# Optimization experiments

Measured on AMD Instinct MI355X. Metric: run time of the kernel, lower is better.

Reference implementation:

```python
"""One inference step of a 2-layer interleaved hybrid decoder trunk (short gated conv / multi-scale pooling).

Layer i uses token mixer (i mod 2): even layers = LFM2-style short gated convolution,
odd layers = PoolFormer-style multi-scale causal pooling. Every layer is followed by a dense
SwiGLU FFN. Pre-RMSNorm before every sub-layer, plain residual adds, one final RMSNorm.
16 learned meta tokens are prepended to prompt sequences (positions 0..15) and dropped from y_prompt.

Inputs:
  x_prompt   (BATCH, SEQ, D_MODEL)              new prompt sequences (tokens at positions 16..SEQ+15)
  x_sample   (DEC_BATCH, DEC_SEQ, D_MODEL)      new tokens at positions PAST_LEN..PAST_LEN+DEC_SEQ-1
  state_conv (N_CONV_LAYERS, DEC_BATCH, 2, D_MODEL)   last 2 gated conv inputs C*v per conv layer
  state_pool (N_POOL_LAYERS, DEC_BATCH, 15, D_MODEL)  last 15 normalised pooling inputs per pool layer
  weights (see setup_inputs)
Outputs (tuple):
  y_prompt        (BATCH, SEQ, D_MODEL)
  y_sample        (DEC_BATCH, DEC_SEQ, D_MODEL)
  new_conv_prompt (N_CONV_LAYERS, BATCH, 2, D_MODEL)
  new_pool_prompt (N_POOL_LAYERS, BATCH, 15, D_MODEL)
  new_conv_sample (N_CONV_LAYERS, DEC_BATCH, 2, D_MODEL)
  new_pool_sample (N_POOL_LAYERS, DEC_BATCH, 15, D_MODEL)
(Assumes DEPTH >= 2 so both mixer types occur.)
"""
import jax, jax.numpy as jnp
from jax import lax

D_MODEL = 2048
BATCH = 4
SEQ = 2048
DEPTH = 2
DEC_BATCH = 128
DEC_SEQ = 8
PAST_LEN = 16384

N_META = 16
CONV_WIDTH = 3
CONV_HIST = CONV_WIDTH - 1
POOL_WINDOWS = (2, 4, 8, 16)
N_POOL_GROUPS = len(POOL_WINDOWS)
POOL_GROUP_DIM = D_MODEL // N_POOL_GROUPS
POOL_HIST = max(POOL_WINDOWS) - 1
D_FF = ((8 * D_MODEL + 3 * 256 - 1) // (3 * 256)) * 256
N_CONV_LAYERS = (DEPTH + 1) // 2
N_POOL_LAYERS = DEPTH // 2
EPS = 1e-6


def rmsnorm(x, g):
    xf = x.astype(jnp.float32)
    y = xf * lax.rsqrt(jnp.mean(xf * xf, axis=-1, keepdims=True) + EPS)
    return (y * g.astype(jnp.float32)).astype(x.dtype)


def conv_mixer(h, hist, w_in, w_dw, w_out):
    T = h.shape[1]
    bcv = h @ w_in
    b, c, v = jnp.split(bcv, 3, axis=-1)
    u = c * v
    u_full = jnp.concatenate([hist.astype(u.dtype), u], axis=1)
    conv = sum(w_dw[k] * u_full[:, k:k + T] for k in range(CONV_WIDTH))
    y = (b * conv) @ w_out
    return y, u_full[:, -CONV_HIST:]


def pool_mixer(h, hist, t0, w_pool, scale):
    B, T, D = h.shape
    u = jnp.concatenate([hist.astype(h.dtype), h], axis=1)
    cs = jnp.cumsum(u.astype(jnp.float32), axis=1)
    cs = jnp.concatenate([jnp.zeros((B, 1, D), jnp.float32), cs], axis=1)
    end = cs[:, POOL_HIST + 1:POOL_HIST + 1 + T]
    start = jnp.concatenate(
        [cs[:, POOL_HIST + 1 - w:POOL_HIST + 1 - w + T, g * POOL_GROUP_DIM:(g + 1) * POOL_GROUP_DIM]
         for g, w in enumerate(POOL_WINDOWS)], axis=-1)
    win = jnp.repeat(jnp.asarray(POOL_WINDOWS, jnp.float32), POOL_GROUP_DIM)
    pos = (t0 + jnp.arange(T, dtype=jnp.int32)).astype(jnp.float32)
    count = jnp.minimum(win[None, :], pos[:, None] + 1.0)
    p = ((end - start) / count - h.astype(jnp.float32)).astype(h.dtype)
    pg = p.reshape(B, T, N_POOL_GROUPS, POOL_GROUP_DIM)
    out = jnp.einsum('btgc,gcd->btgd', pg, w_pool).reshape(B, T, D)
    return out * scale, u[:, -POOL_HIST:]


def swiglu(h, w_gu, w_down):
    g, u = jnp.split(h @ w_gu, 2, axis=-1)
    return (jax.nn.silu(g) * u) @ w_down


def trunk(x, conv_states, pool_states, t0, norm_mix, norm_ffn, norm_final,
          conv_w_in, conv_w_dw, conv_w_out, pool_w, pool_scale, ffn_w_gate_up, ffn_w_down):
    h = x
    new_conv, new_pool = [], []
    for i in range(DEPTH):
        n = rmsnorm(h, norm_mix[i])
        j = i // 2
        if i % 2 == 0:
            y, s = conv_mixer(n, conv_states[j], conv_w_in[j], conv_w_dw[j], conv_w_out[j])
            new_conv.append(s)
        else:
            y, s = pool_mixer(n, pool_states[j], t0, pool_w[j], pool_scale[j])
            new_pool.append(s)
        h = h + y
        h = h + swiglu(rmsnorm(h, norm_ffn[i]), ffn_w_gate_up[i], ffn_w_down[i])
    return rmsnorm(h, norm_final), jnp.stack(new_conv), jnp.stack(new_pool)


def setup_inputs(seed: int = 0) -> dict:
    key = jax.random.key(seed)
    ks = jax.random.split(key, 16)
    f32 = jnp.float32
    D, F = D_MODEL, D_FF
    nrm = lambda k, s, sc: jax.random.normal(k, s, f32) * sc
    return {
        "x_prompt": nrm(ks[0], (BATCH, SEQ, D), 1.0),
        "x_sample": nrm(ks[1], (DEC_BATCH, DEC_SEQ, D), 1.0),
        "state_conv": nrm(ks[2], (N_CONV_LAYERS, DEC_BATCH, CONV_HIST, D), 1.0),
        "state_pool": nrm(ks[3], (N_POOL_LAYERS, DEC_BATCH, POOL_HIST, D), 1.0),
        "meta_tokens": nrm(ks[4], (N_META, D), 1.0),
        "norm_mix": 1.0 + nrm(ks[5], (DEPTH, D), 0.05),
        "norm_ffn": 1.0 + nrm(ks[6], (DEPTH, D), 0.05),
        "norm_final": 1.0 + nrm(ks[7], (D,), 0.05),
        "conv_w_in": nrm(ks[8], (N_CONV_LAYERS, D, 3 * D), D ** -0.5),
        "conv_w_dw": nrm(ks[9], (N_CONV_LAYERS, CONV_WIDTH, D), CONV_WIDTH ** -0.5),
        "conv_w_out": nrm(ks[10], (N_CONV_LAYERS, D, D), D ** -0.5),
        "pool_w": nrm(ks[11], (N_POOL_LAYERS, N_POOL_GROUPS, POOL_GROUP_DIM, POOL_GROUP_DIM), POOL_GROUP_DIM ** -0.5),
        "pool_scale": 1.0 + nrm(ks[12], (N_POOL_LAYERS, D), 0.1),
        "ffn_w_gate_up": nrm(ks[13], (DEPTH, D, 2 * F), D ** -0.5),
        "ffn_w_down": nrm(ks[14], (DEPTH, F, D), F ** -0.5),
    }


def reference(x_prompt, x_sample, state_conv, state_pool, meta_tokens, norm_mix, norm_ffn, norm_final,
              conv_w_in, conv_w_dw, conv_w_out, pool_w, pool_scale, ffn_w_gate_up, ffn_w_down):
    weights = (norm_mix, norm_ffn, norm_final, conv_w_in, conv_w_dw, conv_w_out,
               pool_w, pool_scale, ffn_w_gate_up, ffn_w_down)
    B = x_prompt.shape[0]
    meta = jnp.broadcast_to(meta_tokens.astype(x_prompt.dtype)[None], (B, N_META, D_MODEL))
    xp = jnp.concatenate([meta, x_prompt], axis=1)
    zc = jnp.zeros((N_CONV_LAYERS, B, CONV_HIST, D_MODEL), x_prompt.dtype)
    zp = jnp.zeros((N_POOL_LAYERS, B, POOL_HIST, D_MODEL), x_prompt.dtype)
    yp, new_conv_prompt, new_pool_prompt = trunk(xp, zc, zp, 0, *weights)
    y_prompt = yp[:, N_META:]
    y_sample, new_conv_sample, new_pool_sample = trunk(x_sample, state_conv, state_pool, PAST_LEN, *weights)
    return (y_prompt, y_sample, new_conv_prompt, new_pool_prompt, new_conv_sample, new_pool_sample)
```

## Files before the change

kernel.hip:

```cpp
#include <hip/hip_runtime.h>
#include <hip/hip_cooperative_groups.h>
#include <cstdio>
#include <cstdint>
namespace cg = cooperative_groups;

namespace pg8 {
#define PG8_LAS __attribute__((address_space(3)))
typedef unsigned short bf16_t;
typedef short bf16x8 __attribute__((ext_vector_type(8)));
typedef float f32x4 __attribute__((ext_vector_type(4)));
typedef unsigned u32x4 __attribute__((ext_vector_type(4)));
constexpr int BM = 256, BK = 64, HALF = 128, HTB = HALF * BK * 2  , STAGE_BYTES = 8 * HTB, NXCD = 8, WGM = 8;

__host__ __device__ __forceinline__ int lds_byte(int r, int c) { const int st = (r >> 4) * 2 + (c >> 5), rr = r & 15, cc = c & 31, ob = rr * 64 + cc * 2; return st * 1024 + (ob ^ (((ob >> 9) & 1) << 5)); }
__host__ __device__ __forceinline__ void stage_rc(int b, int& R, int& C) { const int st = b / 1024, sb = b % 1024, swz = sb ^ (((sb >> 9) & 1) << 5); R = (st >> 1) * 16 + swz / 64; C = (st & 1) * 32 + (swz % 64) / 2; }
__host__ __device__ __forceinline__ int perm32(int rho) { const int n = rho >> 4, i = rho & 15; return 8 * (i >> 2) + 4 * n + (i & 3); }

struct Unit { int pm, pn; };
struct Gemm { const bf16_t* A; const bf16_t* Bt; int lda, K, grp; };

struct StaticOrder {
    int nM, nN, nwg, G, c;
    __host__ __device__ void init(int nM_, int nN_, int G_, int c_) { nM = nM_; nN = nN_; nwg = nM * nN; G = G_; c = c_; }
    __host__ __device__ bool next(int i, Unit& u) const {
        const long L = (long)i * G + c; if (L >= nwg) return false;
        int wgid = (int)L; { const int q = nwg / NXCD, r = nwg % NXCD, xcd = wgid % NXCD, off = wgid / NXCD; wgid = (xcd < r ? xcd * (q + 1) : r * (q + 1) + (xcd - r) * q) + off; }
        const int nig = WGM * nN, gid = wgid / nig, fm = gid * WGM, gsz = (nM - fm) < WGM ? (nM - fm) : WGM;
        u.pm = fm + ((wgid % nig) % gsz); u.pn = (wgid % nig) / gsz; return true;
    }
};

__device__ __forceinline__ unsigned cvt_pk_bf16(float lo, float hi) { unsigned r; asm volatile("v_cvt_pk_bf16_f32 %0, %1, %2" : "=v"(r) : "v"(lo), "v"(hi)); return r; }

constexpr int DM = 2048, DFF = 5632, NSS = 32;

__device__ __forceinline__ float row_rs(const float* SS, int row, int fq) {
    const f32x4 p0 = *(const f32x4*)(SS + (size_t)row * NSS + fq * 8), p1 = *(const f32x4*)(SS + (size_t)row * NSS + fq * 8 + 4);
    float s = ((p0[0] + p0[1]) + (p0[2] + p0[3])) + ((p1[0] + p1[1]) + (p1[2] + p1[3]));
    s += __shfl_xor(s, 16); s += __shfl_xor(s, 32);
    return 1.0f / sqrtf(s * (1.0f / DM) + 1e-6f);
}

struct EpiConvIn {
    static constexpr bool PERM = true;
    bf16_t* Bb; bf16_t* Uu;
    __device__ __forceinline__ void operator()(const f32x4 (&acc)[2][2][4][2], const Unit& u, int wr, int wc, int fr, int fq) const {
        const int row0 = u.pm * BM + wr * 64 + fr;
        if (u.pn < 8) {
            const int col0 = u.pn * BM + wc * 32 + 8 * fq;
#pragma unroll
            for (int ai = 0; ai < 2; ++ai)
#pragma unroll
                for (int m = 0; m < 4; ++m) { bf16_t* rowp = Bb + (size_t)(row0 + ai * HALF + m * 16) * DM + col0;
#pragma unroll
                    for (int bj = 0; bj < 2; ++bj) { const f32x4 v0 = acc[ai][bj][m][0], v1 = acc[ai][bj][m][1];
                        u32x4 w; w.x = cvt_pk_bf16(v0[0], v0[1]); w.y = cvt_pk_bf16(v0[2], v0[3]); w.z = cvt_pk_bf16(v1[0], v1[1]); w.w = cvt_pk_bf16(v1[2], v1[3]);
                        *(u32x4*)(rowp + bj * HALF) = w; } }
        } else {
            const int col0 = (u.pn - 8) * HALF + wc * 32 + 8 * fq;
#pragma unroll
            for (int ai = 0; ai < 2; ++ai)
#pragma unroll
                for (int m = 0; m < 4; ++m) { bf16_t* rowp = Uu + (size_t)(row0 + ai * HALF + m * 16) * DM + col0;
                    const f32x4 v0 = acc[ai][0][m][0] * acc[ai][1][m][0], v1 = acc[ai][0][m][1] * acc[ai][1][m][1];
                    u32x4 w; w.x = cvt_pk_bf16(v0[0], v0[1]); w.y = cvt_pk_bf16(v0[2], v0[3]); w.z = cvt_pk_bf16(v1[0], v1[1]); w.w = cvt_pk_bf16(v1[2], v1[3]);
                    *(u32x4*)rowp = w; }
        }
    }
};
__device__ __forceinline__ float silu_mul(float g, float u) { return g * __builtin_amdgcn_rcpf(1.0f + __expf(-g)) * u; }
struct EpiGateUp {
    static constexpr bool PERM = true;
    bf16_t* Act; const float* SS;
    __device__ __forceinline__ void operator()(const f32x4 (&acc)[2][2][4][2], const Unit& u, int wr, int wc, int fr, int fq) const {
        const int row0 = u.pm * BM + wr * 64 + fr, col0 = u.pn * HALF + wc * 32 + 8 * fq;
#pragma unroll
        for (int ai = 0; ai < 2; ++ai)
#pragma unroll
            for (int m = 0; m < 4; ++m) { const int row = row0 + ai * HALF + m * 16; const float rs = row_rs(SS, row, fq);
                f32x4 a0, a1;
#pragma unroll
                for (int j = 0; j < 4; ++j) { a0[j] = silu_mul(acc[ai][0][m][0][j] * rs, acc[ai][1][m][0][j] * rs); a1[j] = silu_mul(acc[ai][0][m][1][j] * rs, acc[ai][1][m][1][j] * rs); }
                u32x4 w; w.x = cvt_pk_bf16(a0[0], a0[1]); w.y = cvt_pk_bf16(a0[2], a0[3]); w.z = cvt_pk_bf16(a1[0], a1[1]); w.w = cvt_pk_bf16(a1[2], a1[3]);
                *(u32x4*)(Act + (size_t)row * DFF + col0) = w; }
    }
};
template <bool HAS_SCALE, bool HAS_OUT> struct EpiRes {
    static constexpr bool PERM = true;
    float* H; const float* cscale; const float* gvec; bf16_t* Xo; float* SS;
    __device__ __forceinline__ void operator()(const f32x4 (&acc)[2][2][4][2], const Unit& u, int wr, int wc, int fr, int fq) const {
        const int row0 = u.pm * BM + wr * 64 + fr, col0 = u.pn * BM + wc * 32 + 8 * fq;
        f32x4 cs[2][2], gv[2][2];
#pragma unroll
        for (int bj = 0; bj < 2; ++bj)
#pragma unroll
            for (int n = 0; n < 2; ++n) { cs[bj][n] = HAS_SCALE ? *(const f32x4*)(cscale + col0 + bj * HALF + 4 * n) : (f32x4){1.f, 1.f, 1.f, 1.f};
                                          gv[bj][n] = HAS_OUT ? *(const f32x4*)(gvec + col0 + bj * HALF + 4 * n) : (f32x4){1.f, 1.f, 1.f, 1.f}; }
#pragma unroll
        for (int ai = 0; ai < 2; ++ai)
#pragma unroll
            for (int m = 0; m < 4; ++m) { const int row = row0 + ai * HALF + m * 16; float* hp = H + (size_t)row * DM + col0; float ssq = 0.f;
#pragma unroll
                for (int bj = 0; bj < 2; ++bj) { f32x4 h0 = *(const f32x4*)(hp + bj * HALF), h1 = *(const f32x4*)(hp + bj * HALF + 4);
                    if (HAS_SCALE) { h0 += acc[ai][bj][m][0] * cs[bj][0]; h1 += acc[ai][bj][m][1] * cs[bj][1]; } else { h0 += acc[ai][bj][m][0]; h1 += acc[ai][bj][m][1]; }
                    *(f32x4*)(hp + bj * HALF) = h0; *(f32x4*)(hp + bj * HALF + 4) = h1;
                    ssq += ((h0[0] * h0[0] + h0[1] * h0[1]) + (h0[2] * h0[2] + h0[3] * h0[3])) + ((h1[0] * h1[0] + h1[1] * h1[1]) + (h1[2] * h1[2] + h1[3] * h1[3]));
                    if (HAS_OUT) { const f32x4 g0 = h0 * gv[bj][0], g1 = h1 * gv[bj][1];
                        u32x4 w; w.x = cvt_pk_bf16(g0[0], g0[1]); w.y = cvt_pk_bf16(g0[2], g0[3]); w.z = cvt_pk_bf16(g1[0], g1[1]); w.w = cvt_pk_bf16(g1[2], g1[3]);
                        *(u32x4*)(Xo + (size_t)row * DM + col0 + bj * HALF) = w; } }
                ssq += __shfl_xor(ssq, 16); ssq += __shfl_xor(ssq, 32);
                if (fq == 0) SS[(size_t)row * NSS + u.pn * 4 + wc] = ssq;
                asm volatile("" ::: "memory"); }
    }
};

template <class Epi, class Sched, bool ALIGN_EPI = false, bool SP2 = false>
__device__ __forceinline__ void gemm_phase(PG8_LAS unsigned char* lds, const Gemm g, const Sched& S, const Epi& E) {
    const int tid = threadIdx.x, wid = __builtin_amdgcn_readfirstlane(tid >> 6), lane = tid & 63, wr = wid >> 2, wc = wid & 3, fr = lane & 15, fq = lane >> 4;
    const int K = g.K, nt = K / BK, lda = g.lda;
    unsigned voffA[2], voffB[2];
#pragma unroll
    for (int i = 0; i < 2; ++i) { int R, C; stage_rc(tid * 16 + i * 8192, R, C); const int Rb = Epi::PERM ? ((R & ~31) + perm32(R & 31)) : R;
        voffA[i] = (unsigned)(R * lda + C) * 2u; voffB[i] = (unsigned)(Rb * K + C) * 2u; }
    const size_t kstep = (size_t)(BK * 2);
    const size_t hstepA = (size_t)HALF * lda * 2, hstepB = (size_t)HALF * K * 2;
    const size_t tstepA = 2 * hstepA, tstepB = 2 * hstepB;
    const unsigned ldsw = (unsigned)wid * 1024u;
    const int aoff = lds_byte(wr * 64 + fr, fq * 8), boff = lds_byte(wc * 32 + fr, fq * 8);
#define PG8_SA(b, h) (((b) * 2 + (h)) * HTB)
#define PG8_SB(b, h) ((4 + (b) * 2 + (h)) * HTB)
#define PG8_STAGE(bufoff, gbase, voff) do { _Pragma("unroll") for (int _i = 0; _i < 2; ++_i) \
        __builtin_amdgcn_global_load_lds((const unsigned*)((const char*)(gbase) + (voff)[_i]), (PG8_LAS unsigned*)(lds + (bufoff) + ldsw + _i * 8192), 16, 0, 0); } while (0)
#define PG8_LDA(dst, b, h) do { _Pragma("unroll") for (int m = 0; m < 4; ++m) _Pragma("unroll") for (int k = 0; k < 2; ++k) dst[m][k] = *(const PG8_LAS bf16x8*)(lds + PG8_SA(b, h) + aoff + m * 2048 + k * 1024); } while (0)
#define PG8_LDB(dst, b, h) do { _Pragma("unroll") for (int n = 0; n < 2; ++n) _Pragma("unroll") for (int k = 0; k < 2; ++k) dst[n][k] = *(const PG8_LAS bf16x8*)(lds + PG8_SB(b, h) + boff + n * 2048 + k * 1024); } while (0)
#define PG8_MMA(ai, bj, At, Bt) do { __builtin_amdgcn_s_setprio(1); _Pragma("unroll") for (int m = 0; m < 4; ++m) _Pragma("unroll") for (int n = 0; n < 2; ++n) _Pragma("unroll") for (int k = 0; k < 2; ++k) \
        acc[ai][bj][m][n] = __builtin_amdgcn_mfma_f32_16x16x32_bf16(Bt[n][k], At[m][k], acc[ai][bj][m][n], 0, 0, 0); __builtin_amdgcn_s_setprio(0); } while (0)
#define PG8_WAIT_V(n) asm volatile("s_waitcnt vmcnt(" #n ")" ::: "memory")
#define PG8_WAIT_L(n) asm volatile("s_waitcnt lgkmcnt(" #n ")" ::: "memory")
#define PG8_BAR __builtin_amdgcn_s_barrier()
#define PG8_SCHED __builtin_amdgcn_sched_barrier(0)
#define PG8_AOFF(u_) ((size_t)(u_).pm * tstepA + (g.grp ? (size_t)((u_).pn / g.grp) * (size_t)K * 2 : (size_t)0))
    Unit cur, nxt; int ui = 0;
    if (!S.next(0, cur)) return;
    f32x4 acc[2][2][4][2];
#pragma unroll
    for (int a = 0; a < 2; ++a)
#pragma unroll
        for (int b = 0; b < 2; ++b)
#pragma unroll
            for (int m = 0; m < 4; ++m)
#pragma unroll
                for (int n = 0; n < 2; ++n) acc[a][b][m][n] = (f32x4){0.f, 0.f, 0.f, 0.f};
    bf16x8 At[4][2], B0[2][2], B1[2][2];
    const char* cA = (const char*)g.A + PG8_AOFF(cur); const char* cB = (const char*)g.Bt + (size_t)cur.pn * tstepB;
    if constexpr (SP2) {
        PG8_STAGE(PG8_SB(0, 0), cB, voffB); PG8_STAGE(PG8_SB(0, 1), cB + hstepB, voffB); PG8_STAGE(PG8_SA(0, 0), cA, voffA); PG8_STAGE(PG8_SA(0, 1), cA + hstepA, voffA);
        if (wr == 1) PG8_BAR;
        PG8_WAIT_V(2); PG8_BAR;
        PG8_STAGE(PG8_SB(1, 0), cB + kstep, voffB); PG8_STAGE(PG8_SA(1, 0), cA + kstep, voffA); PG8_STAGE(PG8_SB(1, 1), cB + hstepB + kstep, voffB);
        PG8_WAIT_V(6); PG8_BAR;
    } else {
        PG8_STAGE(PG8_SB(0, 0), cB, voffB); PG8_STAGE(PG8_SA(0, 0), cA, voffA); PG8_STAGE(PG8_SB(0, 1), cB + hstepB, voffB); PG8_STAGE(PG8_SA(0, 1), cA + hstepA, voffA);
        if (wr == 1) PG8_BAR;
        PG8_WAIT_V(4); PG8_BAR;
        PG8_STAGE(PG8_SB(1, 0), cB + kstep, voffB); PG8_STAGE(PG8_SA(1, 0), cA + kstep, voffA); PG8_STAGE(PG8_SB(1, 1), cB + hstepB + kstep, voffB);
        PG8_WAIT_V(6); PG8_BAR;
    }
    for (;;) {
        const bool has_next = S.next(ui + 1, nxt);
        const char* nA = has_next ? (const char*)g.A + PG8_AOFF(nxt) : cA; const char* nB = has_next ? (const char*)g.Bt + (size_t)nxt.pn * tstepB : cB;
        for (int t = 0; t < nt; t += 2) {
            const bool last = (t == nt - 2);
            const char* a1 = cA + (size_t)(t + 1) * kstep;
            const char* a2 = last ? nA : cA + (size_t)(t + 2) * kstep; const char* b2 = last ? nB : cB + (size_t)(t + 2) * kstep;
            const char* a3 = a2 + kstep; const char* b3 = b2 + kstep;
            if constexpr (SP2) {
            PG8_LDB(B0, 0, 0); PG8_LDB(B1, 0, 1); PG8_SCHED; PG8_LDA(At, 0, 0); PG8_STAGE(PG8_SA(1, 1), a1 + hstepA, voffA);
            PG8_WAIT_V(8); PG8_WAIT_L(0); PG8_BAR; PG8_MMA(0, 0, At, B0); PG8_MMA(0, 1, At, B1); PG8_BAR; PG8_SCHED;
            PG8_LDA(At, 0, 1); PG8_STAGE(PG8_SB(0, 0), b2, voffB); PG8_STAGE(PG8_SB(0, 1), b2 + hstepB, voffB); PG8_STAGE(PG8_SA(0, 0), a2, voffA);
            PG8_WAIT_V(8); PG8_WAIT_L(0); PG8_BAR; PG8_MMA(1, 0, At, B0); PG8_MMA(1, 1, At, B1); PG8_BAR; PG8_SCHED;
            PG8_LDB(B0, 1, 0); PG8_LDB(B1, 1, 1); PG8_SCHED; PG8_LDA(At, 1, 0); PG8_STAGE(PG8_SA(0, 1), a2 + hstepA, voffA);
            PG8_WAIT_V(8); PG8_WAIT_L(0); PG8_BAR; PG8_MMA(0, 0, At, B0); PG8_MMA(0, 1, At, B1); PG8_BAR; PG8_SCHED;
            PG8_LDA(At, 1, 1); PG8_STAGE(PG8_SB(1, 0), b3, voffB); PG8_STAGE(PG8_SB(1, 1), b3 + hstepB, voffB); PG8_STAGE(PG8_SA(1, 0), a3, voffA);
            PG8_WAIT_V(8); PG8_WAIT_L(0); PG8_BAR; PG8_MMA(1, 0, At, B0); PG8_MMA(1, 1, At, B1); PG8_BAR; PG8_SCHED;
            } else {
            PG8_LDB(B0, 0, 0); PG8_SCHED; PG8_LDA(At, 0, 0); PG8_STAGE(PG8_SA(1, 1), a1 + hstepA, voffA);
            PG8_WAIT_L(8); PG8_BAR; PG8_WAIT_L(0); PG8_MMA(0, 0, At, B0); PG8_BAR; PG8_SCHED;
            PG8_LDB(B1, 0, 1); PG8_STAGE(PG8_SB(0, 0), b2, voffB);
            PG8_BAR; PG8_WAIT_L(0); PG8_MMA(0, 1, At, B1); PG8_BAR;
            PG8_LDA(At, 0, 1); PG8_STAGE(PG8_SA(0, 0), a2, voffA);
            PG8_BAR; PG8_WAIT_L(0); PG8_MMA(1, 0, At, B0); PG8_BAR; PG8_SCHED;
            PG8_STAGE(PG8_SB(0, 1), b2 + hstepB, voffB);
            PG8_WAIT_V(6); PG8_BAR; PG8_MMA(1, 1, At, B1); PG8_BAR;
            PG8_LDB(B0, 1, 0); PG8_SCHED; PG8_LDA(At, 1, 0); PG8_STAGE(PG8_SA(0, 1), a2 + hstepA, voffA);
            PG8_WAIT_L(8); PG8_BAR; PG8_WAIT_L(0); PG8_MMA(0, 0, At, B0); PG8_BAR; PG8_SCHED;
            PG8_LDB(B1, 1, 1); PG8_STAGE(PG8_SB(1, 0), b3, voffB);
            PG8_BAR; PG8_WAIT_L(0); PG8_MMA(0, 1, At, B1); PG8_BAR;
            PG8_LDA(At, 1, 1); PG8_STAGE(PG8_SA(1, 0), a3, voffA);
            PG8_BAR; PG8_WAIT_L(0); PG8_MMA(1, 0, At, B0); PG8_BAR; PG8_SCHED;
            PG8_STAGE(PG8_SB(1, 1), b3 + hstepB, voffB);
            PG8_WAIT_V(6); PG8_BAR; PG8_MMA(1, 1, At, B1); PG8_BAR;
            }
        }
        if constexpr (ALIGN_EPI) { if (wr == 0) PG8_BAR; }
        E(acc, cur, wr, wc, fr, fq);
        if (!has_next) break;
#pragma unroll
        for (int a = 0; a < 2; ++a)
#pragma unroll
            for (int b = 0; b < 2; ++b)
#pragma unroll
                for (int m = 0; m < 4; ++m)
#pragma unroll
                    for (int n = 0; n < 2; ++n) acc[a][b][m][n] = (f32x4){0.f, 0.f, 0.f, 0.f};
        cur = nxt; cA = nA; cB = nB; ++ui;
        if constexpr (ALIGN_EPI) { if (wr == 1) PG8_BAR; }
    }
    PG8_WAIT_V(0);
    if constexpr (!ALIGN_EPI) { if (wr == 0) PG8_BAR; }
    PG8_BAR;
#undef PG8_AOFF
#undef PG8_SA
#undef PG8_SB
#undef PG8_STAGE
#undef PG8_LDA
#undef PG8_LDB
#undef PG8_MMA
#undef PG8_WAIT_V
#undef PG8_WAIT_L
#undef PG8_BAR
#undef PG8_SCHED
}
}

#ifndef PG8_SP2
#define PG8_SP2 true
#endif
#ifndef PG8_ALIGN
#define PG8_ALIGN true
#endif

constexpr int NWAVES = 8;
constexpr int D = 2048, FF = 5632, BATCH = 4, SEQ = 2048, NMETA = 16, TP = SEQ + NMETA  , DEC_B = 128, DEC_T = 8;
constexpr int MPROMPT = BATCH * TP  , MSAMPLE = DEC_B * DEC_T  , MREAL = MPROMPT + MSAMPLE  , MP = 9472  , NMT = MP / 256;
constexpr int PHIST = 15, NSS = pg8::NSS;
constexpr float EPS = 1e-6f;
static_assert(MP % 256 == 0 && MP >= MREAL, "row padding");
constexpr size_t O_YP = 0, O_YS = O_YP + (size_t)BATCH * SEQ * D, O_NCP = O_YS + (size_t)MSAMPLE * D, O_NPP = O_NCP + (size_t)BATCH * 2 * D,
                 O_NCS = O_NPP + (size_t)BATCH * PHIST * D, O_NPS = O_NCS + (size_t)DEC_B * 2 * D, O_END = O_NPS + (size_t)DEC_B * PHIST * D;
constexpr size_t MiB = 1u << 20;
constexpr size_t WS_WIN = 0;
constexpr size_t WS_WOUT = 24 * MiB;
constexpr size_t WS_WPOOL = 32 * MiB;
constexpr size_t WS_WGU = 34 * MiB;
constexpr size_t WS_WDN = 122 * MiB;
constexpr size_t WS_XA = 166 * MiB, WS_XB = 203 * MiB;
constexpr size_t WS_BB = 240 * MiB, WS_UU = 277 * MiB;
constexpr size_t WS_H = 314 * MiB;
constexpr size_t WS_ACT = 388 * MiB;
constexpr size_t WS_SS = 490 * MiB;
constexpr size_t WS_END = 492 * MiB;
static_assert((size_t)MP * D * 2 <= 37 * MiB && (size_t)MP * D * 4 <= 74 * MiB && (size_t)MP * FF * 2 <= 102 * MiB, "ws map");
constexpr int LDS_BYTES = 147456;

#define GAS __attribute__((address_space(1)))
#define LAS __attribute__((address_space(3)))
typedef unsigned short bf16;
typedef unsigned v4u __attribute__((ext_vector_type(4)));
typedef unsigned v2u __attribute__((ext_vector_type(2)));
typedef float f32x4 __attribute__((ext_vector_type(4)));
#define LDS_WAIT() asm volatile("s_waitcnt lgkmcnt(0)" ::: "memory")
__device__ __forceinline__ unsigned f2bf(float f) { unsigned u = __builtin_bit_cast(unsigned, f); return (u + 0x7fffu + ((u >> 16) & 1u)) >> 16; }
__device__ __forceinline__ unsigned pk2(float lo, float hi) { return f2bf(lo) | (f2bf(hi) << 16); }
__device__ __forceinline__ float bf_lo(unsigned w) { return __builtin_bit_cast(float, w << 16); }
__device__ __forceinline__ float bf_hi(unsigned w) { return __builtin_bit_cast(float, w & 0xffff0000u); }
__device__ __forceinline__ float wave_sum(float v) {
#pragma unroll
    for (int o = 1; o < 64; o <<= 1) v += __shfl_xor(v, o);
    return v;
}

struct Args {
    const float *x_prompt, *x_sample, *state_conv, *state_pool, *meta, *norm_mix, *norm_ffn, *norm_final, *w_in, *w_dw, *w_out, *pool_w, *pool_scale, *w_gu, *w_dn;
    float* out; unsigned char* ws;
};

__device__ __forceinline__ void p0_transpose_item(const float* W, int K, int N, bf16* WT, int drow0, LAS float* scr, int k0, int n0, int lane) {
#pragma unroll 8
    for (int i = 0; i < 32; ++i) { const int kk = 2 * i + (lane >> 5); scr[kk * 33 + (lane & 31)] = W[(size_t)(k0 + kk) * N + n0 + (lane & 31)]; }
    LDS_WAIT(); asm volatile("" ::: "memory");
    const int c = lane & 7;
#pragma unroll
    for (int j = 0; j < 4; ++j) { const int n = (lane >> 3) + 8 * j; const LAS float* s = scr + (8 * c) * 33 + n;
        v4u o; o.x = pk2(s[0 * 33], s[1 * 33]); o.y = pk2(s[2 * 33], s[3 * 33]); o.z = pk2(s[4 * 33], s[5 * 33]); o.w = pk2(s[6 * 33], s[7 * 33]);
        *(GAS v4u*)(WT + (size_t)(drow0 + n) * K + k0 + 8 * c) = o; }
    LDS_WAIT(); asm volatile("" ::: "memory");
}
__device__ __forceinline__ int pair_row(int n0, int NH) { const int s = n0 >= NH ? 1 : 0, j = n0 - s * NH; return (j >> 7) * 256 + s * 128 + (j & 127); }

__device__ __forceinline__ const float* x_row(const Args& a, int r) {
    if (r < MPROMPT) { const int b = r / TP, t = r - b * TP; return t < NMETA ? a.meta + (size_t)t * D : a.x_prompt + ((size_t)b * SEQ + (t - NMETA)) * D; }
    if (r < MREAL) return a.x_sample + (size_t)(r - MPROMPT) * D;
    return nullptr;
}

__global__ void __launch_bounds__(NWAVES * 64, 2) fwd_mega(Args a) {
    extern __shared__ __attribute__((aligned(16))) unsigned char lds_raw[];
    cg::grid_group grid = cg::this_grid();
    LAS unsigned char* lds = (LAS unsigned char*)lds_raw;
    const int tid = threadIdx.x, lane = tid & 63, wave = __builtin_amdgcn_readfirstlane(tid >> 6);
    const int G = gridDim.x; const int bx = blockIdx.x;
    const int vcu = (G % 8 == 0) ? (bx % 8) * (G / 8) + bx / 8 : bx;
    const int gw = vcu * NWAVES + wave, NGW = G * NWAVES;
    unsigned char* ws = a.ws;
    bf16* Win_t = (bf16*)(ws + WS_WIN); bf16* Wout_t = (bf16*)(ws + WS_WOUT); bf16* Wpool_t = (bf16*)(ws + WS_WPOOL);
    bf16* Wgu_t = (bf16*)(ws + WS_WGU); bf16* Wdn_t = (bf16*)(ws + WS_WDN);
    bf16* XA = (bf16*)(ws + WS_XA); bf16* XB = (bf16*)(ws + WS_XB); bf16* BB = (bf16*)(ws + WS_BB); bf16* UU = (bf16*)(ws + WS_UU);
    float* H = (float*)(ws + WS_H); bf16* ACT = (bf16*)(ws + WS_ACT); float* SS = (float*)(ws + WS_SS);

    {
        LAS float* scr = (LAS float*)(lds + wave * 16384);
        constexpr int I_IN = (D / 64) * (3 * D / 32), I_OUT = (D / 64) * (D / 32), I_GU = (D / 64) * (2 * FF / 32), I_DN = (FF / 64) * (D / 32), I_PL = 4 * (512 / 64) * (512 / 32);
        constexpr int NITEMS = I_IN + I_OUT + 2 * I_GU + 2 * I_DN + I_PL;
        for (int it = gw; it < NITEMS; it += NGW) {
            int r = it;
            if (r < I_IN) { const int nblk = 3 * D / 32, k0 = 64 * (r / nblk), n0 = 32 * (r % nblk);
                const int drow = n0 < D ? n0 : D + pair_row(n0 - D, D);
                p0_transpose_item(a.w_in, D, 3 * D, Win_t, drow, scr, k0, n0, lane); continue; } r -= I_IN;
            if (r < I_OUT) { const int nblk = D / 32, k0 = 64 * (r / nblk), n0 = 32 * (r % nblk);
                p0_transpose_item(a.w_out, D, D, Wout_t, n0, scr, k0, n0, lane); continue; } r -= I_OUT;
            if (r < 2 * I_GU) { const int l = r / I_GU; r -= l * I_GU; const int nblk = 2 * FF / 32, k0 = 64 * (r / nblk), n0 = 32 * (r % nblk);
                p0_transpose_item(a.w_gu + (size_t)l * D * 2 * FF, D, 2 * FF, Wgu_t + (size_t)l * 2 * FF * D, pair_row(n0, FF), scr, k0, n0, lane); continue; } r -= 2 * I_GU;
            if (r < 2 * I_DN) { const int l = r / I_DN; r -= l * I_DN; const int nblk = D / 32, k0 = 64 * (r / nblk), n0 = 32 * (r % nblk);
                p0_transpose_item(a.w_dn + (size_t)l * FF * D, FF, D, Wdn_t + (size_t)l * D * FF, n0, scr, k0, n0, lane); continue; } r -= 2 * I_DN;
            { const int gq = r / 128; r -= gq * 128; const int nblk = 512 / 32, k0 = 64 * (r / nblk), n0 = 32 * (r % nblk);
                p0_transpose_item(a.pool_w + (size_t)gq * 512 * 512, 512, 512, Wpool_t + (size_t)gq * 512 * 512, n0, scr, k0, n0, lane); }
        }
        for (int r = gw; r < MP; r += NGW) {
            const float* xr = x_row(a, r);
            GAS f32x4* hrow = (GAS f32x4*)(H + (size_t)r * D) + lane; GAS v2u* orow = (GAS v2u*)(XA + (size_t)r * D) + lane;
            f32x4 v[8]; float s = 0.f;
#pragma unroll
            for (int j = 0; j < 8; ++j) { v[j] = xr ? ((const GAS f32x4*)xr)[lane + 64 * j] : (f32x4){0.f, 0.f, 0.f, 0.f}; s += (v[j][0] * v[j][0] + v[j][1] * v[j][1]) + (v[j][2] * v[j][2] + v[j][3] * v[j][3]); }
            const float rs = 1.0f / sqrtf(wave_sum(s) * (1.0f / D) + EPS);
#pragma unroll
            for (int j = 0; j < 8; ++j) { const f32x4 gm = ((const GAS f32x4*)a.norm_mix)[lane + 64 * j]; const f32x4 o = v[j] * rs * gm;
                hrow[64 * j] = v[j]; v2u w; w.x = pk2(o[0], o[1]); w.y = pk2(o[2], o[3]); orow[64 * j] = w; }
        }
    }
    grid.sync();

    {
        pg8::Gemm g{XA, Win_t, D, D, 0}; pg8::StaticOrder S; S.init(NMT, 3 * D / 256, G, bx);
        pg8::EpiConvIn E{BB, UU};
        pg8::gemm_phase<pg8::EpiConvIn, pg8::StaticOrder, PG8_ALIGN, PG8_SP2>(lds, g, S, E);
    }
    grid.sync();

    for (int r = gw; r < MREAL; r += NGW) {
        const bool smp = r >= MPROMPT; const int rr = smp ? r - MPROMPT : r; const int b = smp ? rr / DEC_T : rr / TP; const int t = smp ? rr - b * DEC_T : rr - b * TP; const int T = smp ? DEC_T : TP;
        const float* hist = a.state_conv + (size_t)b * 2 * D;
#pragma unroll
        for (int j = 0; j < 4; ++j) {
            const int c = j * 512 + lane * 8;
            const v4u bb = *(const GAS v4u*)(BB + (size_t)r * D + c), u0 = *(const GAS v4u*)(UU + (size_t)r * D + c);
            float u0f[8], u1f[8], u2f[8], bf[8];
#pragma unroll
            for (int q = 0; q < 4; ++q) { u0f[2 * q] = bf_lo(u0[q]); u0f[2 * q + 1] = bf_hi(u0[q]); bf[2 * q] = bf_lo(bb[q]); bf[2 * q + 1] = bf_hi(bb[q]); }
            if (t >= 1) { const v4u w = *(const GAS v4u*)(UU + (size_t)(r - 1) * D + c);
#pragma unroll
                for (int q = 0; q < 4; ++q) { u1f[2 * q] = bf_lo(w[q]); u1f[2 * q + 1] = bf_hi(w[q]); } }
            else if (smp) { const f32x4 h0 = *(const GAS f32x4*)(hist + D + c), h1 = *(const GAS f32x4*)(hist + D + c + 4);
#pragma unroll
                for (int q = 0; q < 4; ++q) { u1f[q] = h0[q]; u1f[4 + q] = h1[q]; } }
            else {
#pragma unroll
                for (int q = 0; q < 8; ++q) u1f[q] = 0.f; }
            if (t >= 2) { const v4u w = *(const GAS v4u*)(UU + (size_t)(r - 2) * D + c);
#pragma unroll
                for (int q = 0; q < 4; ++q) { u2f[2 * q] = bf_lo(w[q]); u2f[2 * q + 1] = bf_hi(w[q]); } }
            else if (smp) { const f32x4 h0 = *(const GAS f32x4*)(hist + (size_t)t * D + c), h1 = *(const GAS f32x4*)(hist + (size_t)t * D + c + 4);
#pragma unroll
                for (int q = 0; q < 4; ++q) { u2f[q] = h0[q]; u2f[4 + q] = h1[q]; } }
            else {
#pragma unroll
                for (int q = 0; q < 8; ++q) u2f[q] = 0.f; }
            float o[8];
#pragma unroll
            for (int h = 0; h < 2; ++h) { const f32x4 w0 = *(const GAS f32x4*)(a.w_dw + c + 4 * h), w1 = *(const GAS f32x4*)(a.w_dw + D + c + 4 * h), w2 = *(const GAS f32x4*)(a.w_dw + 2 * D + c + 4 * h);
#pragma unroll
                for (int q = 0; q < 4; ++q) { const int e = 4 * h + q; o[e] = bf[e] * (w0[q] * u2f[e] + w1[q] * u1f[e] + w2[q] * u0f[e]); } }
            v4u w; w.x = pk2(o[0], o[1]); w.y = pk2(o[2], o[3]); w.z = pk2(o[4], o[5]); w.w = pk2(o[6], o[7]);
            *(GAS v4u*)(XB + (size_t)r * D + c) = w;
            if (t >= T - 2) { float* dst = a.out + (smp ? O_NCS : O_NCP) + ((size_t)b * 2 + (t - (T - 2))) * D + c;
                *(GAS f32x4*)dst = (f32x4){u0f[0], u0f[1], u0f[2], u0f[3]}; *(GAS f32x4*)(dst + 4) = (f32x4){u0f[4], u0f[5], u0f[6], u0f[7]}; }
        }
    }
    grid.sync();

    {
        pg8::Gemm g{XB, Wout_t, D, D, 0}; pg8::StaticOrder S; S.init(NMT, D / 256, G, bx);
        pg8::EpiRes<false, true> E{H, nullptr, a.norm_ffn, XA, SS};
        pg8::gemm_phase<pg8::EpiRes<false, true>, pg8::StaticOrder, PG8_ALIGN, PG8_SP2>(lds, g, S, E);
    }
    grid.sync();

    {
        pg8::Gemm g{XA, Wgu_t, D, D, 0}; pg8::StaticOrder S; S.init(NMT, 2 * FF / 256, G, bx);
        pg8::EpiGateUp E{ACT, SS};
        pg8::gemm_phase<pg8::EpiGateUp, pg8::StaticOrder, PG8_ALIGN, PG8_SP2>(lds, g, S, E);
    }
    grid.sync();

    {
        pg8::Gemm g{ACT, Wdn_t, FF, FF, 0}; pg8::StaticOrder S; S.init(NMT, D / 256, G, bx);
        pg8::EpiRes<false, false> E{H, nullptr, nullptr, nullptr, SS};
        pg8::gemm_phase<pg8::EpiRes<false, false>, pg8::StaticOrder, PG8_ALIGN, PG8_SP2>(lds, g, S, E);
    }
    grid.sync();

    {
        constexpr int CH = 8;
        constexpr int NCH_P = TP / CH  , ITEMS_P = BATCH * NCH_P * 8, ITEMS = ITEMS_P + DEC_B * 8;
        static_assert(TP % CH == 0 && DEC_T == CH, "pool chunking");
        for (int it = gw; it < ITEMS; it += NGW) {
            const int cs = it & 7, seq_chunk = it >> 3;
            const bool smp = it >= ITEMS_P;
            const int b = smp ? seq_chunk - BATCH * NCH_P : seq_chunk / NCH_P, t0 = smp ? 0 : (seq_chunk - b * NCH_P) * CH;
            const int base = smp ? MPROMPT + b * DEC_T : b * TP;
            const int c0 = cs * 256 + lane * 4, gi = cs >> 1, W = 2 << gi;
            const float* hist = a.state_pool + (size_t)b * PHIST * D;
            float rsv = 0.f;
            { const int t = t0 - 15 + lane; if (lane < CH + 15 && t >= 0) { const float* p = SS + (size_t)(base + t) * NSS; float s = 0.f;
#pragma unroll
                for (int q = 0; q < 8; ++q) { const f32x4 v = *(const GAS f32x4*)(p + 4 * q); s += (v[0] + v[1]) + (v[2] + v[3]); }
                rsv = 1.0f / sqrtf(s * (1.0f / D) + EPS); } }
            const f32x4 gm = *(const GAS f32x4*)(a.norm_mix + D + c0);
            f32x4 nv[CH + 15];
#pragma unroll
            for (int i = 0; i < CH + 15; ++i) { const int t = t0 - 15 + i; f32x4 v = (f32x4){0.f, 0.f, 0.f, 0.f};
                const float rsi = __shfl(rsv, i);
                if (i >= 16 - W) {
                    if (t >= 0) v = *(const GAS f32x4*)(H + (size_t)(base + t) * D + c0) * gm * rsi;
                    else if (smp) v = *(const GAS f32x4*)(hist + (size_t)(t + PHIST) * D + c0); }
                nv[i] = v; }
            f32x4 S4 = (f32x4){0.f, 0.f, 0.f, 0.f};
#pragma unroll
            for (int i = 0; i < 15; ++i) if (i >= 16 - W) S4 += nv[i];
#pragma unroll
            for (int k = 0; k < CH; ++k) { const int t = t0 + k; const f32x4 nt = nv[15 + k]; S4 += nt;
                const float cnt = smp ? (float)W : fminf((float)W, (float)(t + 1));
                const f32x4 p = S4 / cnt - nt;
                v2u w; w.x = pk2(p[0], p[1]); w.y = pk2(p[2], p[3]); *(GAS v2u*)(XB + (size_t)(base + t) * D + c0) = w;
                f32x4 old = nv[k];
                if (W == 8) old = nv[k + 8]; else if (W == 4) old = nv[k + 12]; else if (W == 2) old = nv[k + 14];
                S4 -= old;
                if (smp) *(GAS f32x4*)(a.out + O_NPS + ((size_t)b * PHIST + 7 + t) * D + c0) = nt;
                else if (t >= TP - PHIST) *(GAS f32x4*)(a.out + O_NPP + ((size_t)b * PHIST + (t - (TP - PHIST))) * D + c0) = nt; }
            if (smp) {
#pragma unroll
                for (int k = 0; k < 7; ++k) *(GAS f32x4*)(a.out + O_NPS + ((size_t)b * PHIST + k) * D + c0) = *(const GAS f32x4*)(hist + (size_t)(k + 8) * D + c0); }
        }
    }
    grid.sync();

    {
        pg8::Gemm g{XB, Wpool_t, D, 512, 2}; pg8::StaticOrder S; S.init(NMT, D / 256, G, bx);
        pg8::EpiRes<true, true> E{H, a.pool_scale, a.norm_ffn + D, XA, SS};
        pg8::gemm_phase<pg8::EpiRes<true, true>, pg8::StaticOrder, PG8_ALIGN, PG8_SP2>(lds, g, S, E);
    }
    grid.sync();

    {
        pg8::Gemm g{XA, Wgu_t + (size_t)2 * FF * D, D, D, 0}; pg8::StaticOrder S; S.init(NMT, 2 * FF / 256, G, bx);
        pg8::EpiGateUp E{ACT, SS};
        pg8::gemm_phase<pg8::EpiGateUp, pg8::StaticOrder, PG8_ALIGN, PG8_SP2>(lds, g, S, E);
    }
    grid.sync();

    {
        pg8::Gemm g{ACT, Wdn_t + (size_t)D * FF, FF, FF, 0}; pg8::StaticOrder S; S.init(NMT, D / 256, G, bx);
        pg8::EpiRes<false, false> E{H, nullptr, nullptr, nullptr, SS};
        pg8::gemm_phase<pg8::EpiRes<false, false>, pg8::StaticOrder, PG8_ALIGN, PG8_SP2>(lds, g, S, E);
    }
    grid.sync();

    for (int r = gw; r < MREAL; r += NGW) {
        float* dst;
        if (r < MPROMPT) { const int b = r / TP, t = r - b * TP; if (t < NMETA) continue; dst = a.out + O_YP + ((size_t)b * SEQ + (t - NMETA)) * D; }
        else dst = a.out + O_YS + (size_t)(r - MPROMPT) * D;
        float s = 0.f; { const float v = lane < NSS ? SS[(size_t)r * NSS + lane] : 0.f; s = wave_sum(v); }
        const float rs = 1.0f / sqrtf(s * (1.0f / D) + EPS);
        const GAS f32x4* hrow = (const GAS f32x4*)(H + (size_t)r * D) + lane;
        f32x4 v[8];
#pragma unroll
        for (int j = 0; j < 8; ++j) v[j] = hrow[64 * j];
#pragma unroll
        for (int j = 0; j < 8; ++j) { const f32x4 gm = ((const GAS f32x4*)a.norm_final)[lane + 64 * j]; ((GAS f32x4*)dst)[lane + 64 * j] = v[j] * rs * gm; }
    }
}

extern "C" void kernel_launch(void* const* d_in, const int* in_sizes, int n_in, void* d_out, int out_size, void* d_ws, size_t ws_size, hipStream_t stream) {
    static int grid = 0;
    if (grid == 0) {
        if (n_in != 15 || (size_t)out_size != O_END || ws_size < WS_END) { fprintf(stderr, "kernel_launch: unexpected shapes: n_in %d out %d ws %zu\n", n_in, out_size, ws_size); grid = -1; return; }
        int dev = 0, cus = 0, per_cu = 0;
        if (hipGetDevice(&dev) != hipSuccess || hipDeviceGetAttribute(&cus, hipDeviceAttributeMultiprocessorCount, dev) != hipSuccess) { grid = -1; return; }
        if (hipFuncSetAttribute((const void*)fwd_mega, hipFuncAttributeMaxDynamicSharedMemorySize, LDS_BYTES) != hipSuccess) { fprintf(stderr, "kernel_launch: hipFuncSetAttribute failed\n"); grid = -1; return; }
        if (hipOccupancyMaxActiveBlocksPerMultiprocessor(&per_cu, (const void*)fwd_mega, NWAVES * 64, LDS_BYTES) != hipSuccess || per_cu < 1) { fprintf(stderr, "kernel_launch: occupancy query says %d\n", per_cu); per_cu = 1; }
        (void)hipGetLastError();
        grid = cus * 1;
    }
    if (grid < 0) return;
    Args a{};
    a.x_prompt = (const float*)d_in[0]; a.x_sample = (const float*)d_in[1]; a.state_conv = (const float*)d_in[2]; a.state_pool = (const float*)d_in[3]; a.meta = (const float*)d_in[4];
    a.norm_mix = (const float*)d_in[5]; a.norm_ffn = (const float*)d_in[6]; a.norm_final = (const float*)d_in[7]; a.w_in = (const float*)d_in[8]; a.w_dw = (const float*)d_in[9];
    a.w_out = (const float*)d_in[10]; a.pool_w = (const float*)d_in[11]; a.pool_scale = (const float*)d_in[12]; a.w_gu = (const float*)d_in[13]; a.w_dn = (const float*)d_in[14];
    a.out = (float*)d_out; a.ws = (unsigned char*)d_ws;
    void* args[] = {&a};
    hipError_t e = hipLaunchCooperativeKernel((const void*)fwd_mega, dim3(grid), dim3(NWAVES * 64), args, LDS_BYTES, stream);
    if (e != hipSuccess) fprintf(stderr, "kernel_launch: cooperative launch failed: %s (grid %d)\n", hipGetErrorString(e), grid);
}
```

Before: 2.186 ms.

## Replace cooperative grid syncs with hierarchical per-XCD atomic barrier

Swaps the cooperative-groups grid.sync calls between GEMM phases for a custom two-level barrier. Workgroups first gather on a per-XCD counter, then one representative per XCD meets on a top-level counter, with generation counters and spin timeouts as a safety net. The goal is to cut barrier latency and cross-die atomic traffic on the chiplet GPU. It adds control words in the workspace and LDS, plus the risk of deadlocks or memory-ordering bugs if the fences are insufficient.

Result: faster. 1.990 ms (-8.9%).

```diff
diff --git a/kernel.hip b/kernel.hip
--- a/kernel.hip
+++ b/kernel.hip
@@ -116,7 +116,8 @@
 
 template <class Epi, class Sched, bool ALIGN_EPI = false, bool SP2 = false>
 __device__ __forceinline__ void gemm_phase(PG8_LAS unsigned char* lds, const Gemm g, const Sched& S, const Epi& E) {
-    const int tid = threadIdx.x, wid = __builtin_amdgcn_readfirstlane(tid >> 6), lane = tid & 63, wr = wid >> 2, wc = wid & 3, fr = lane & 15, fq = lane >> 4;
+    int tid_ = threadIdx.x; asm volatile("" : "+v"(tid_));
+    const int tid = tid_, wid = __builtin_amdgcn_readfirstlane(tid >> 6), lane = tid & 63, wr = wid >> 2, wc = wid & 3, fr = lane & 15, fq = lane >> 4;
     const int K = g.K, nt = K / BK, lda = g.lda;
     unsigned voffA[2], voffB[2];
 #pragma unroll
@@ -259,8 +260,10 @@
 constexpr size_t WS_H = 314 * MiB;
 constexpr size_t WS_ACT = 388 * MiB;
 constexpr size_t WS_SS = 490 * MiB;
-constexpr size_t WS_END = 492 * MiB;
+constexpr size_t WS_CTL = 492 * MiB;
+constexpr size_t WS_END = 493 * MiB;
 static_assert((size_t)MP * D * 2 <= 37 * MiB && (size_t)MP * D * 4 <= 74 * MiB && (size_t)MP * FF * 2 <= 102 * MiB, "ws map");
+constexpr int LDSCTL_OFF = 131072;
 constexpr int LDS_BYTES = 147456;
 
 #define GAS __attribute__((address_space(1)))
@@ -278,6 +281,69 @@
 #pragma unroll
     for (int o = 1; o < 64; o <<= 1) v += __shfl_xor(v, o);
     return v;
+}
+
+
+typedef GAS unsigned gu32;
+#define XB_TMO      128
+#define XB_XCNT(j)  (256  + 64 * (j))
+#define XB_XSUB(j)  (1280 + 64 * (j))
+#define XB_XGEN(j)  (2304 + 64 * (j))
+#define XB_TOP      3328
+#define XB_TOPGEN   3392
+#define XCD_BAR_WORDS 3456
+#define XB_SPIN_CAP (1u << 18)
+__device__ __forceinline__ unsigned xb_ld(unsigned* p)              { return __hip_atomic_load(p, __ATOMIC_RELAXED, __HIP_MEMORY_SCOPE_AGENT); }
+__device__ __forceinline__ unsigned xb_add(unsigned* p, unsigned v) { return __hip_atomic_fetch_add(p, v, __ATOMIC_RELAXED, __HIP_MEMORY_SCOPE_AGENT); }
+__device__ __forceinline__ unsigned xb_xcc_id() { return (unsigned)__builtin_amdgcn_s_getreg((3 << 11) | 20) & 0xFu; }
+#define XB_SPIN(cond, bar) do { unsigned _sp = 0; while (cond) { __builtin_amdgcn_s_sleep(1); \
+    if ((++_sp & 255u) == 0u) { if (xb_ld(&(bar)[XB_TMO])) break; if (_sp > XB_SPIN_CAP) { atomicAdd(&(bar)[XB_TMO], 1u); break; } } } } while (0)
+struct XcdBarrier { unsigned* bar; unsigned x; volatile LAS unsigned* st; };
+__device__ __forceinline__ XcdBarrier xcd_barrier_post(unsigned* bar, volatile LAS unsigned* st) {
+    XcdBarrier b; b.bar = bar; b.x = xb_xcc_id(); b.st = st;
+    if (threadIdx.x == 0) (void)xb_add(&bar[XB_XCNT(b.x)], 1u);
+    return b;
+}
+__device__ __forceinline__ void xcd_barrier_complete(unsigned* bar, unsigned x, unsigned& nloc, unsigned& nx) {
+    const unsigned G = gridDim.x * gridDim.y * gridDim.z;
+    unsigned sum, cnt, mine, sp = 0u;
+    for (;;) {
+        sum = 0u; cnt = 0u; mine = 0u;
+#pragma unroll
+        for (unsigned j = 0; j < 16; ++j) { const unsigned c = xb_ld(&bar[XB_XCNT(j)]); sum += c; cnt += (c > 0u) ? 1u : 0u; mine = (j == x) ? c : mine; }
+        if (sum == G) break;
+        __builtin_amdgcn_s_sleep(1);
+        if ((++sp & 255u) == 0u) { if (xb_ld(&bar[XB_TMO])) break; if (sp > XB_SPIN_CAP) { atomicAdd(&bar[XB_TMO], 1u); break; } }
+    }
+    nloc = mine > 0u ? mine : 1u; nx = cnt > 0u ? cnt : 1u;
+}
+__device__ __forceinline__ void xcd_barrier(const XcdBarrier& b) {
+    asm volatile("s_waitcnt vmcnt(0)" ::: "memory");
+    __syncthreads();
+    if (threadIdx.x == 0) {
+        unsigned* bar = b.bar;
+        __builtin_amdgcn_s_waitcnt(0);
+        unsigned nloc = b.st[0], nx = b.st[1];
+        if (nloc == 0u) { xcd_barrier_complete(bar, b.x, nloc, nx); b.st[0] = nloc; b.st[1] = nx; }
+        const unsigned old = xb_add(&bar[XB_XSUB(b.x)], 1u);
+        const unsigned gen = old / nloc;
+        if (old + 1u == (gen + 1u) * nloc) {
+            __builtin_amdgcn_fence(__ATOMIC_RELEASE, "agent");
+            asm volatile("s_waitcnt vmcnt(0)" ::: "memory");
+            const unsigned og = xb_add(&bar[XB_TOP], 1u);
+            const unsigned tg = og / nx;
+            if (og + 1u == (tg + 1u) * nx) xb_add(&bar[XB_TOPGEN], 1u);
+            else XB_SPIN(xb_ld(&bar[XB_TOPGEN]) == tg, bar);
+            __builtin_amdgcn_fence(__ATOMIC_ACQUIRE, "agent");
+            xb_add(&bar[XB_XGEN(b.x)], 1u);
+            asm volatile("s_waitcnt vmcnt(0)" ::: "memory");
+        } else {
+            XB_SPIN(xb_ld(&bar[XB_XGEN(b.x)]) == gen, bar);
+            __builtin_amdgcn_fence(__ATOMIC_ACQUIRE, "agent");
+            asm volatile("s_waitcnt vmcnt(0)" ::: "memory");
+        }
+    }
+    __syncthreads();
 }
 
 struct Args {
@@ -317,6 +383,10 @@
     bf16* Wgu_t = (bf16*)(ws + WS_WGU); bf16* Wdn_t = (bf16*)(ws + WS_WDN);
     bf16* XA = (bf16*)(ws + WS_XA); bf16* XB = (bf16*)(ws + WS_XB); bf16* BB = (bf16*)(ws + WS_BB); bf16* UU = (bf16*)(ws + WS_UU);
     float* H = (float*)(ws + WS_H); bf16* ACT = (bf16*)(ws + WS_ACT); float* SS = (float*)(ws + WS_SS);
+    unsigned* ctl = (unsigned*)(ws + WS_CTL);
+    if (tid < 64) ((LAS unsigned*)(lds + LDSCTL_OFF))[tid] = 0u;
+    if (bx == 0) for (int i = tid; i < XCD_BAR_WORDS; i += NWAVES * 64) __hip_atomic_store(ctl + i, 0u, __ATOMIC_RELAXED, __HIP_MEMORY_SCOPE_AGENT);
+    __syncthreads();
 
     {
         LAS float* scr = (LAS float*)(lds + wave * 16384);
@@ -349,13 +419,15 @@
         }
     }
     grid.sync();
+    (void)xcd_barrier_post(ctl, (volatile LAS unsigned*)(lds + LDSCTL_OFF) + 8);
+#define GRID_BAR() do { XcdBarrier bar_; bar_.bar = (unsigned*)(a.ws + WS_CTL); bar_.x = xb_xcc_id(); bar_.st = (volatile LAS unsigned*)(lds + LDSCTL_OFF) + 8; xcd_barrier(bar_); } while (0)
 
     {
         pg8::Gemm g{XA, Win_t, D, D, 0}; pg8::StaticOrder S; S.init(NMT, 3 * D / 256, G, bx);
         pg8::EpiConvIn E{BB, UU};
         pg8::gemm_phase<pg8::EpiConvIn, pg8::StaticOrder, PG8_ALIGN, PG8_SP2>(lds, g, S, E);
     }
-    grid.sync();
+    GRID_BAR();
 
     for (int r = gw; r < MREAL; r += NGW) {
         const bool smp = r >= MPROMPT; const int rr = smp ? r - MPROMPT : r; const int b = smp ? rr / DEC_T : rr / TP; const int t = smp ? rr - b * DEC_T : rr - b * TP; const int T = smp ? DEC_T : TP;
@@ -396,28 +468,28 @@
                 *(GAS f32x4*)dst = (f32x4){u0f[0], u0f[1], u0f[2], u0f[3]}; *(GAS f32x4*)(dst + 4) = (f32x4){u0f[4], u0f[5], u0f[6], u0f[7]}; }
         }
     }
-    grid.sync();
+    GRID_BAR();
 
     {
         pg8::Gemm g{XB, Wout_t, D, D, 0}; pg8::StaticOrder S; S.init(NMT, D / 256, G, bx);
         pg8::EpiRes<false, true> E{H, nullptr, a.norm_ffn, XA, SS};
         pg8::gemm_phase<pg8::EpiRes<false, true>, pg8::StaticOrder, PG8_ALIGN, PG8_SP2>(lds, g, S, E);
     }
-    grid.sync();
+    GRID_BAR();
 
     {
         pg8::Gemm g{XA, Wgu_t, D, D, 0}; pg8::StaticOrder S; S.init(NMT, 2 * FF / 256, G, bx);
         pg8::EpiGateUp E{ACT, SS};
         pg8::gemm_phase<pg8::EpiGateUp, pg8::StaticOrder, PG8_ALIGN, PG8_SP2>(lds, g, S, E);
     }
-    grid.sync();
+    GRID_BAR();
 
     {
         pg8::Gemm g{ACT, Wdn_t, FF, FF, 0}; pg8::StaticOrder S; S.init(NMT, D / 256, G, bx);
         pg8::EpiRes<false, false> E{H, nullptr, nullptr, nullptr, SS};
         pg8::gemm_phase<pg8::EpiRes<false, false>, pg8::StaticOrder, PG8_ALIGN, PG8_SP2>(lds, g, S, E);
     }
-    grid.sync();
+    GRID_BAR();
 
     {
         constexpr int CH = 8;
@@ -462,28 +534,28 @@
                 for (int k = 0; k < 7; ++k) *(GAS f32x4*)(a.out + O_NPS + ((size_t)b * PHIST + k) * D + c0) = *(const GAS f32x4*)(hist + (size_t)(k + 8) * D + c0); }
         }
     }
-    grid.sync();
+    GRID_BAR();
 
     {
         pg8::Gemm g{XB, Wpool_t, D, 512, 2}; pg8::StaticOrder S; S.init(NMT, D / 256, G, bx);
         pg8::EpiRes<true, true> E{H, a.pool_scale, a.norm_ffn + D, XA, SS};
         pg8::gemm_phase<pg8::EpiRes<true, true>, pg8::StaticOrder, PG8_ALIGN, PG8_SP2>(lds, g, S, E);
     }
-    grid.sync();
+    GRID_BAR();
 
     {
         pg8::Gemm g{XA, Wgu_t + (size_t)2 * FF * D, D, D, 0}; pg8::StaticOrder S; S.init(NMT, 2 * FF / 256, G, bx);
         pg8::EpiGateUp E{ACT, SS};
         pg8::gemm_phase<pg8::EpiGateUp, pg8::StaticOrder, PG8_ALIGN, PG8_SP2>(lds, g, S, E);
     }
-    grid.sync();
+    GRID_BAR();
 
     {
         pg8::Gemm g{ACT, Wdn_t + (size_t)D * FF, FF, FF, 0}; pg8::StaticOrder S; S.init(NMT, D / 256, G, bx);
         pg8::EpiRes<false, false> E{H, nullptr, nullptr, nullptr, SS};
         pg8::gemm_phase<pg8::EpiRes<false, false>, pg8::StaticOrder, PG8_ALIGN, PG8_SP2>(lds, g, S, E);
     }
-    grid.sync();
+    GRID_BAR();
 
     for (int r = gw; r < MREAL; r += NGW) {
         float* dst;
```
